# Kernel tuning notes

Measured on AMD Instinct MI355X. Metric: run time of the kernel, lower is better.

The kernel has to match this reference:

```python
import math
import jax
import jax.numpy as jnp
from jax import lax
import numpy as np

D_MODEL = 2048
BATCH = 4
SEQ = 4096
DEPTH = 2

GRID_W = 64
CTX_LEN = 256
N_MOD = 6
N_BRANCH = 3
BRANCH_W = D_MODEL // 2
ML_HEADS = 4
ML_DV = BRANCH_W // ML_HEADS
ML_DQK = ML_DV // 2
ML_CHUNK = 64
MLA_HEADS = 8
MLA_Q_LORA = 512
MLA_KV_LORA = 512
MLA_NOPE = 128
MLA_ROPE = 64
MLA_DV = BRANCH_W // MLA_HEADS
MLA_DQK = MLA_NOPE + MLA_ROPE
ATTN_BLOCK = 128
ROPE_THETA = 10000.0
S5_WIDTH = BRANCH_W
S5_GROUP = 16
S5_GROUPS = S5_WIDTH // S5_GROUP
S5_STATE = 64
D_FF = 4 * D_MODEL
EPS = 1e-6
NEG_BIG = -1e30
IN_SIZES = (ML_HEADS * ML_DQK, ML_HEADS * ML_DQK, ML_HEADS * ML_DV, ML_HEADS * ML_DV, 4 * ML_HEADS, MLA_Q_LORA, MLA_KV_LORA, MLA_ROPE, S5_WIDTH, N_BRANCH * D_MODEL)
D_IN = sum(IN_SIZES)


def rms_norm(x, g):
    xf = x.astype(jnp.float32)
    y = xf * lax.rsqrt(jnp.mean(xf * xf, axis=-1, keepdims=True) + EPS)
    return (y * g.astype(jnp.float32)).astype(x.dtype)


def modulate(h, shift, scale):
    return h * (1.0 + scale) + shift


def split_cols(z):
    bounds = np.cumsum(IN_SIZES)[:-1].tolist()
    return jnp.split(z, bounds, axis=-1)


def flip_time(a, direction, axis):
    return jnp.flip(a, axis=axis) if direction == 1 else a


def axial_rope_tables(n_tokens):
    rows = n_tokens // GRID_W
    row = jnp.repeat(jnp.arange(rows, dtype=jnp.float32), GRID_W)
    col = jnp.tile(jnp.arange(GRID_W, dtype=jnp.float32), rows)
    n_freq = MLA_ROPE // 4
    inv_freq = ROPE_THETA ** (-jnp.arange(n_freq, dtype=jnp.float32) / n_freq)
    ang_r = row[:, None] * inv_freq
    ang_c = col[:, None] * inv_freq
    return (jnp.cos(ang_r), jnp.sin(ang_r), jnp.cos(ang_c), jnp.sin(ang_c))


def rotate_half_pairs(x, cos, sin):
    m = x.shape[-1] // 2
    x1, x2 = x[..., :m], x[..., m:]
    c, s = cos[:, None, :], sin[:, None, :]
    return jnp.concatenate([x1 * c - x2 * s, x2 * c + x1 * s], axis=-1)


def axial_rope(x, rope):
    cos_r, sin_r, cos_c, sin_c = rope
    xf = x.astype(jnp.float32)
    half = MLA_ROPE // 2
    out = jnp.concatenate([rotate_half_pairs(xf[..., :half], cos_r, sin_r), rotate_half_pairs(xf[..., half:], cos_c, sin_c)], axis=-1)
    return out.astype(x.dtype)


def mlstm_prep(q, k, v, gates, gate_b):
    b, t, _ = q.shape

    def heads(a, dh):
        return a.reshape(b, t, ML_HEADS, dh).transpose(0, 2, 1, 3).astype(jnp.float32)

    qh = heads(q, ML_DQK) * (ML_DQK ** -0.5)
    kh = heads(k, ML_DQK)
    vh = heads(v, ML_DV)
    g = (gates.reshape(b, t, 4, ML_HEADS).astype(jnp.float32) + gate_b.astype(jnp.float32)).transpose(2, 0, 3, 1)
    log_gates = ((g[0], jax.nn.log_sigmoid(g[1])), (g[2], jax.nn.log_sigmoid(g[3])))
    return qh, kh, vh, log_gates


def mlstm_chunkwise(q, k, v, log_i, log_f, state):
    b, h, t, _ = q.shape
    nc = t // ML_CHUNK

    def chunks(a):
        return jnp.moveaxis(a.reshape(a.shape[:2] + (nc, ML_CHUNK) + a.shape[3:]), 2, 0)

    causal = jnp.tril(jnp.ones((ML_CHUNK, ML_CHUNK), dtype=bool))

    def step(carry, inp):
        c_mat, n_vec, m = carry
        qc, kc, vc, lic, lfc = inp
        cum_f = jnp.cumsum(lfc, axis=-1)
        log_w = jnp.where(causal, cum_f[..., :, None] - cum_f[..., None, :] + lic[..., None, :], NEG_BIG)
        log_inter = cum_f + m[..., None]
        m_t = jnp.maximum(log_inter, jnp.max(log_w, axis=-1))
        w_inter = jnp.exp(log_inter - m_t)
        s = jnp.einsum('bhtd,bhsd->bhts', qc, kc) * jnp.exp(log_w - m_t[..., None])
        num = w_inter[..., None] * jnp.einsum('bhtd,bhdv->bhtv', qc, c_mat) + jnp.einsum('bhts,bhsv->bhtv', s, vc)
        den = w_inter * jnp.einsum('bhtd,bhd->bht', qc, n_vec) + jnp.sum(s, axis=-1)
        h_out = num / jnp.maximum(jnp.abs(den), jnp.exp(-m_t))[..., None]
        log_to_end = cum_f[..., -1:] - cum_f + lic
        m_new = jnp.maximum(cum_f[..., -1] + m, jnp.max(log_to_end, axis=-1))
        decay = jnp.exp(cum_f[..., -1] + m - m_new)
        w_end = jnp.exp(log_to_end - m_new[..., None])
        c_mat = decay[..., None, None] * c_mat + jnp.einsum('bhs,bhsd,bhsv->bhdv', w_end, kc, vc)
        n_vec = decay[..., None] * n_vec + jnp.einsum('bhs,bhsd->bhd', w_end, kc)
        return (c_mat, n_vec, m_new), h_out

    state, hs = lax.scan(step, state, (chunks(q), chunks(k), chunks(v), chunks(log_i), chunks(log_f)))
    hs = jnp.moveaxis(hs, 0, 2).reshape(b, h, t, v.shape[-1])
    return hs, state


def mlstm_bidir(ctx_in, lat_in):
    qc, kc, vc, gc = ctx_in
    qx, kx, vx, gx = lat_in
    b = qx.shape[0]
    h_ctx = jnp.zeros(qc.shape[:3] + (ML_DV,), jnp.float32)
    h_lat = jnp.zeros(qx.shape[:3] + (ML_DV,), jnp.float32)
    for d in range(2):
        state0 = (jnp.zeros((b, ML_HEADS, ML_DQK, ML_DV), jnp.float32), jnp.zeros((b, ML_HEADS, ML_DQK), jnp.float32), jnp.zeros((b, ML_HEADS), jnp.float32))
        hc, state_ctx = mlstm_chunkwise(flip_time(qc, d, 2), flip_time(kc, d, 2), flip_time(vc, d, 2), flip_time(gc[d][0], d, 2), flip_time(gc[d][1], d, 2), state0)
        hx, _ = mlstm_chunkwise(flip_time(qx, d, 2), flip_time(kx, d, 2), flip_time(vx, d, 2), flip_time(gx[d][0], d, 2), flip_time(gx[d][1], d, 2), state_ctx)
        h_ctx = h_ctx + flip_time(hc, d, 2)
        h_lat = h_lat + flip_time(hx, d, 2)
    return h_ctx, h_lat


def mlstm_out(h, o, norm_g):
    b, _, t, _ = h.shape
    hn = rms_norm(h.transpose(0, 2, 1, 3), norm_g).reshape(b, t, ML_HEADS * ML_DV)
    return (hn * jax.nn.sigmoid(o.astype(jnp.float32))).astype(o.dtype)


def mla_qkv(q_a, kv_a, k_pe, qa_g, kva_g, w_uq, w_ukv, qn_g, kn_g, rope):
    b, t, _ = q_a.shape
    q = (rms_norm(q_a, qa_g) @ w_uq).reshape(b, t, MLA_HEADS, MLA_DQK)
    kv = (rms_norm(kv_a, kva_g) @ w_ukv).reshape(b, t, MLA_HEADS, MLA_NOPE + MLA_DV)
    k_pe = jnp.broadcast_to(k_pe[:, :, None, :], (b, t, MLA_HEADS, MLA_ROPE))
    k = jnp.concatenate([kv[..., :MLA_NOPE], k_pe], axis=-1)
    v = kv[..., MLA_NOPE:]
    q = rms_norm(q, qn_g)
    k = rms_norm(k, kn_g)
    if rope is not None:
        q = jnp.concatenate([q[..., :MLA_NOPE], axial_rope(q[..., MLA_NOPE:], rope)], axis=-1)
        k = jnp.concatenate([k[..., :MLA_NOPE], axial_rope(k[..., MLA_NOPE:], rope)], axis=-1)
    return q, k, v


def attend(q, k, v):
    s = jnp.einsum('bqhd,bkhd->bhqk', q, k).astype(jnp.float32) * (MLA_DQK ** -0.5)
    p = jax.nn.softmax(s, axis=-1).astype(v.dtype)
    return jnp.einsum('bhqk,bkhd->bqhd', p, v)


def latent_attention(q, k_ctx, v_ctx, k_lat, v_lat):
    k = jnp.concatenate([k_ctx, k_lat], axis=1)
    v = jnp.concatenate([v_ctx, v_lat], axis=1)
    b, t, h, d = q.shape
    nb = t // ATTN_BLOCK
    qb = jnp.moveaxis(q.reshape(b, nb, ATTN_BLOCK, h, d), 1, 0)
    out = lax.map(lambda qi: attend(qi, k, v), qb)
    return jnp.moveaxis(out, 0, 1).reshape(b, t, MLA_HEADS * MLA_DV)


def s5_discretize(a_re, a_im, log_dt, b_re, b_im):
    lam = lax.complex(jnp.minimum(a_re.astype(jnp.float32), -1e-4), a_im.astype(jnp.float32))
    dt = jnp.exp(log_dt.astype(jnp.float32))[:, None]
    lam_bar = jnp.exp(lam * dt)
    b_bar = ((lam_bar - 1.0) / lam)[..., None] * lax.complex(b_re.astype(jnp.float32), b_im.astype(jnp.float32))
    return lam_bar, b_bar


def ssm_combine(e1, e2):
    a1, b1 = e1
    a2, b2 = e2
    return a2 * a1, a2 * b1 + b2


def s5_states(u, lam_bar, b_bar, x0):
    bu = jnp.einsum('gnc,btgc->btgn', b_bar, u)
    bu = bu.at[:, 0].add(lam_bar * x0)
    a = jnp.broadcast_to(lam_bar, bu.shape)
    _, xs = lax.associative_scan(ssm_combine, (a, bu), axis=1)
    return xs


def s5_readout(xs, c_mat):
    return jnp.einsum('gcn,btgn->btgc', c_mat, xs).real


def s5_mixer(u_c, u_x, a_re, a_im, log_dt, b_re, b_im, c_re, c_im, d_skip, w_glu, b_glu, with_ctx_out):
    def grouped(u):
        return u.astype(jnp.float32).reshape(u.shape[0], u.shape[1], S5_GROUPS, S5_GROUP)

    uc, ux = grouped(u_c), grouped(u_x)
    dg = d_skip.astype(jnp.float32).reshape(S5_GROUPS, S5_GROUP)
    yx = dg * ux
    yc = dg * uc if with_ctx_out else None
    for d in range(2):
        lam_bar, b_bar = s5_discretize(a_re[d], a_im[d], log_dt[d], b_re[d], b_im[d])
        c_mat = lax.complex(c_re[d].astype(jnp.float32), c_im[d].astype(jnp.float32))
        x0 = jnp.zeros((uc.shape[0], S5_GROUPS, S5_STATE), jnp.complex64)
        xs_c = s5_states(flip_time(uc, d, 1), lam_bar, b_bar, x0)
        xs_x = s5_states(flip_time(ux, d, 1), lam_bar, b_bar, xs_c[:, -1])
        yx = yx + flip_time(s5_readout(xs_x, c_mat), d, 1)
        if with_ctx_out:
            yc = yc + flip_time(s5_readout(xs_c, c_mat), d, 1)

    def glu(y):
        g = jax.nn.gelu(y.reshape(y.shape[0], y.shape[1], S5_WIDTH)).astype(u_x.dtype)
        return g * jax.nn.sigmoid(g @ w_glu + b_glu)

    return glu(yx), (glu(yc) if with_ctx_out else None)


def merge_branches(branches, gate_pre, w_branch, w_out):
    stacked = jnp.stack(branches, axis=-2)
    b, t = stacked.shape[0], stacked.shape[1]
    gates = jax.nn.sigmoid(gate_pre.reshape(b, t, N_BRANCH, D_MODEL).astype(jnp.float32)).astype(stacked.dtype)
    proj = jnp.einsum('btrc,rcd->btrd', stacked, w_branch)
    return jnp.sum(gates * proj, axis=-2) @ w_out
# ... rest of the reference not shown
```

## Files before the change

kernel.hip:

```cpp
#include <hip/hip_runtime.h>
#include <hip/hip_cooperative_groups.h>
#include <cstdio>
#include <cstdint>
namespace cg = cooperative_groups;

typedef unsigned short bf16_t;
typedef short bf16x8 __attribute__((ext_vector_type(8)));
typedef float f32x4 __attribute__((ext_vector_type(4)));
typedef float f32x2 __attribute__((ext_vector_type(2)));
typedef unsigned u32x4 __attribute__((ext_vector_type(4)));
typedef unsigned u32x2 __attribute__((ext_vector_type(2)));
#define LAS __attribute__((address_space(3)))
#define GAS __attribute__((address_space(1)))

constexpr int DM = 2048, NB = 4, SEQ = 4096, CTXL = 256, NLAT = NB * SEQ, NCTX = NB * CTXL, MROWS = NLAT + NCTX;
constexpr int DIN = 11344, DFF = 8192;
constexpr int NZ1 = 4352;
constexpr int LDZ = 4096;
constexpr int ZQ = 0, ZK = 512, ZO = 1024, ZQA = 2048, ZKVA = 2560, ZU = 3072;
constexpr int NMISC = 80;
constexpr int MLCH = 128, MLNC = 34;
constexpr int S5NCH = 68, S5COLS = NB * S5NCH;
constexpr float EPS = 1e-6f;

// ... 524 lines not shown
        _Pragma("unroll") for (int k = 0; k < 4; ++k) { const int c = tid + 512 * k, r = c >> 4, cc = c & 15; *(u32x4*)(_b + (r * SP + cc * 8) * 2) = kreg[k]; } \
        { const int r = tid >> 4, cc = tid & 15; *(u32x4*)(_b + ((128 + r) * SP + cc * 8) * 2) = vreg; } \
        if (tid < 256) ((float*)(_b + 160 * SP * 2))[tid] = greg; } while (0)
    for (int u = vbid(); u < 256; u += lidx((int)gridDim.x)) {
        const int chain = u >> 3, slice = u & 7, dir = chain & 1, h = (chain >> 1) & 3, b = chain >> 3;
        const float bi = gin(a.in[lidx(I_MLGB)])[l * 16 + (dir * 2 + 0) * 4 + h], bf = gin(a.in[lidx(I_MLGB)])[l * 16 + (dir * 2 + 1) * 4 + h];
        const int i0 = 2 * lane, j0 = dir ? 127 - i0 : i0, j1 = dir ? 126 - i0 : i0 + 1;
        f32x4 acc[2] = {(f32x4){0.f, 0.f, 0.f, 0.f}, (f32x4){0.f, 0.f, 0.f, 0.f}};
        float nv = 0.f, m = 0.f;
        u32x4 kreg[4], vreg; float greg;
        __syncthreads();
        MLS_LOAD(0); __builtin_amdgcn_sched_barrier(0); MLS_STORE(0); __syncthreads();
#pragma unroll 1
        for (int ci = 0; ci < MLNC; ++ci) {
            const int row0 = MLS_ROW0(ci);
            if (ci + 1 < MLNC) MLS_LOAD(ci + 1);
            __builtin_amdgcn_sched_barrier(0);
            const unsigned char* cb_ = sbase + (ci & 1) * BUFB;
            const bf16_t* Ksh = (const bf16_t*)cb_; const bf16_t* Vsh = Ksh + 128 * SP; const float* gs = (const float*)(cb_ + 160 * SP * 2);
            const float li0 = gs[j0] + bi, li1 = gs[j1] + bi;
            const float lf0 = logsigmoidf_(gs[128 + j0] + bf), lf1 = logsigmoidf_(gs[128 + j1] + bf);
            const float S = scan_add_incl(lf0 + lf1, lane);
            const float G1 = S, G0 = S - lf1, a0 = li0 - G0, a1 = li1 - G1;
            const float pmx = scan_max_incl(fmaxf(a0, a1), lane);
            float prev = __shfl_up(pmx, 1); if (lane == 0) prev = -1e30f;
            const float pm0 = fmaxf(prev, a0), pm1 = pmx;
            const float Ftot = __shfl(S, 63), Ac = __shfl(pmx, 63);
            const float Mx = fmaxf(m, Ac), decay = __expf(m - Mx);
            asm volatile("s_waitcnt lgkmcnt(0)" ::: "memory");
            wsh[j0] = __expf(a0 - Mx); wsh[j1] = __expf(a1 - Mx);
            if (slice == 0 && w == 0) { const size_t o = (size_t)(dir * 4 + h) * MROWS + row0;
                MLG[o + j0] = G0; MLG[o + j1] = G1; MLG[(size_t)8 * MROWS + o + j0] = a0; MLG[(size_t)8 * MROWS + o + j1] = a1; MLG[(size_t)16 * MROWS + o + j0] = pm0; MLG[(size_t)16 * MROWS + o + j1] = pm1;
                if (lane == 0) MLM[chain * MLNC + ci] = m; }
            if (slice == 0 && q == 0) MLN[((size_t)chain * MLNC + ci) * 128 + 16 * w + cidx] = nv;
#pragma unroll
            for (int i = 0; i < 2; ++i)
#pragma unroll
                for (int r = 0; r < 4; ++r) Cst[(((size_t)chain * MLNC + ci) * 256 + slice * 32 + 16 * i + 4 * q + r) * 128 + 16 * w + cidx] = (bf16_t)(cvt_pk(acc[i][r], 0.f) & 0xffffu);
            asm volatile("s_waitcnt lgkmcnt(0)" ::: "memory");
            acc[0] *= decay; acc[1] *= decay;
            float nsum = 0.f;
#pragma unroll
            for (int ks = 0; ks < 4; ++ks) {
                const f32x4 w0 = *(const f32x4*)(wsh + 32 * ks + 8 * q), w1 = *(const f32x4*)(wsh + 32 * ks + 8 * q + 4);
                float kf[8]; unpack8(*(const bf16x8*)(Ksh + (16 * w + cidx) * SP + 32 * ks + 8 * q), kf);
#pragma unroll
                for (int e = 0; e < 4; ++e) { kf[e] *= w0[e]; kf[4 + e] *= w1[e]; nsum += kf[e] + kf[4 + e]; }
                const bf16x8 kb = pack8(kf);
#pragma unroll
                for (int i = 0; i < 2; ++i) acc[i] = mfma16(*(const bf16x8*)(Vsh + (16 * i + cidx) * SP + 32 * ks + 8 * q), kb, acc[i]);
            }
            nsum += __shfl_xor(nsum, 16); nsum += __shfl_xor(nsum, 32);
            nv = decay * nv + nsum;
            m = Ftot + Mx;
            __builtin_amdgcn_sched_barrier(0);
            if (ci + 1 < MLNC) MLS_STORE((ci + 1) & 1);
            __syncthreads();
        }
    }
#undef MLS_LOAD
#undef MLS_STORE
#undef MLS_ROW0
    __syncthreads();
}
__device__ __forceinline__ int s5_rowbase(int cc) { const int b = cc / S5NCH, ch = cc - b * S5NCH; const int r1 = NLAT + b * CTXL + ch * 64, r2 = b * SEQ + (ch - 4) * 64; return __builtin_amdgcn_readfirstlane(0) + ((ch < 4) ? r1 : r2); }
constexpr int UPITCH = 1032, XPITCH = 264;
__device__ __forceinline__ void s5_stage_u(const bf16_t* z1, bf16_t* Us, int g, int cb, int tid) {
    u32x4 tmp[4];
#pragma unroll
    for (int i = 0; i < 4; ++i) { const int c = tid + 512 * i, cc = c >> 7, j = (c >> 1) & 63, hf = c & 1;
        const int rowb = s5_rowbase(cb * 16 + cc);
        tmp[i] = *(const u32x4*)(z1 + (size_t)(rowb + j) * LDZ + ZU + g * 16 + 8 * hf); }
    __builtin_amdgcn_sched_barrier(0);
#pragma unroll
    for (int i = 0; i < 4; ++i) { const int c = tid + 512 * i, cc = c >> 7, j = (c >> 1) & 63, hf = c & 1;
        *(u32x4*)(Us + cc * UPITCH + j * 16 + 8 * hf) = tmp[i]; }
}
__device__ __forceinline__ void s5_pass1(unsigned char* ws, unsigned char* sm, int tid) {
    const int w = tid >> 6, lane = tid & 63, cidx = lane & 15, q = lane >> 4;
    const bf16_t* z1 = (const bf16_t*)(ws + O_Z1); const bf16_t* T1 = (const bf16_t*)(ws + O_T1); float* E = (float*)(ws + O_E);
    bf16_t* Us = (bf16_t*)sm;
    for (int u = vbid(); u < 64 * 17; u += lidx((int)gridDim.x)) {
        const int cb = u % 17, g = u / 17;
        __syncthreads();
        s5_stage_u(z1, Us, g, cb, tid);
        __syncthreads();
        f32x4 acc[2] = {(f32x4){0.f, 0.f, 0.f, 0.f}, (f32x4){0.f, 0.f, 0.f, 0.f}};
        const bf16_t* tp = T1 + (size_t)g * 256 * 1024 + (size_t)(2 * w) * 32 * 512 + lane * 8;
        const bf16_t* up = Us + cidx * UPITCH + 8 * q;
#pragma unroll 1
        for (int ks0 = 0; ks0 < 32; ks0 += 8) {
            bf16x8 af[8][2];
#pragma unroll
            for (int i = 0; i < 8; ++i) { af[i][0] = ldg8(tp + 512 * (ks0 + i)); af[i][1] = ldg8(tp + 32 * 512 + 512 * (ks0 + i)); }
            __builtin_amdgcn_sched_barrier(0);
#pragma unroll
            for (int i = 0; i < 8; ++i) { const bf16x8 bfr = *(const bf16x8*)(up + 32 * (ks0 + i)); acc[0] = mfma16(af[i][0], bfr, acc[0]); acc[1] = mfma16(af[i][1], bfr, acc[1]); }
            __builtin_amdgcn_sched_barrier(0);
        }
        const int cc = cb * 16 + cidx;
        *(f32x4*)(E + ((size_t)g * S5COLS + cc) * 256 + (w * 2) * 16 + 4 * q) = acc[0];
        *(f32x4*)(E + ((size_t)g * S5COLS + cc) * 256 + (w * 2 + 1) * 16 + 4 * q) = acc[1];
    }
    __syncthreads();
}
__device__ __forceinline__ void s5_scan(unsigned char* ws, int l, int tid) {
    const f32x2* lamp = (const f32x2*)(ws + O_LAMP) + (size_t)l * 64 * 2 * 65 * 64; const float* E = (const float*)(ws + O_E); bf16_t* X = (bf16_t*)(ws + O_X);
    for (int idx = lidx((int)blockIdx.x) * 512 + tid; idx < 64 * 4 * 2 * 64; idx += lidx((int)gridDim.x) * 512) {
        const int n = idx & 63, dir = (idx >> 6) & 1, b = (idx >> 7) & 3, g = idx >> 9;
        const f32x2 l64 = lamp[((g * 2 + dir) * 65 + 64) * 64 + n];
        float xr = 0.f, xi = 0.f;
#pragma unroll 1
        for (int s0 = 0; s0 < S5NCH; s0 += 17) {
            f32x2 ev[17];
#pragma unroll
            for (int k = 0; k < 17; ++k) { const int step = s0 + k, ch = dir == 0 ? step : (step < 4 ? 3 - step : 71 - step);
                ev[k] = *(const f32x2*)(E + ((size_t)g * S5COLS + b * S5NCH + ch) * 256 + dir * 128 + 2 * n); }
            __builtin_amdgcn_sched_barrier(0);
#pragma unroll
            for (int k = 0; k < 17; ++k) { const int step = s0 + k, ch = dir == 0 ? step : (step < 4 ? 3 - step : 71 - step);
                const size_t o = ((size_t)g * S5COLS + b * S5NCH + ch) * 256 + dir * 128 + 2 * n;
                *(unsigned*)(X + o) = cvt_pk(xr, xi);
                const float nr = l64.x * xr - l64.y * xi + ev[k].x, ni = l64.x * xi + l64.y * xr + ev[k].y; xr = nr; xi = ni; }
        }
    }
}
__device__ __forceinline__ float gelu_tanh(float x) { const float u = 0.7978845608028654f * (x + 0.044715f * x * x * x); return 0.5f * x * (1.f + tanhf(u)); }
__device__ __forceinline__ void s5_pass2(unsigned char* ws, unsigned char* sm, int tid) {
    const int w = tid >> 6, lane = tid & 63, cidx = lane & 15, q = lane >> 4;
    const bf16_t* z1 = (const bf16_t*)(ws + O_Z1); const bf16_t* T2 = (const bf16_t*)(ws + O_T2); const bf16_t* KC = (const bf16_t*)(ws + O_KC); const bf16_t* X = (const bf16_t*)(ws + O_X);
    bf16_t* Gs = (bf16_t*)(ws + O_GS);
    bf16_t* Us = (bf16_t*)sm; bf16_t* Xs = Us + 16 * UPITCH; bf16_t* KCs = Xs + 16 * XPITCH;
    for (int u = vbid(); u < 64 * 17; u += lidx((int)gridDim.x)) {
        const int cb = u % 17, g = u / 17;
        __syncthreads();
        s5_stage_u(z1, Us, g, cb, tid);
        { u32x4 kt[8]; const int cc = tid >> 5, part = tid & 31; const u32x4 xt = *(const u32x4*)(X + ((size_t)g * S5COLS + cb * 16 + cc) * 256 + part * 8);
#pragma unroll
          for (int i = 0; i < 8; ++i) { const int c = tid + 512 * i; kt[i] = *(const u32x4*)(KC + (size_t)g * 128 * 256 + c * 8); }
          __builtin_amdgcn_sched_barrier(0);
          *(u32x4*)(Xs + cc * XPITCH + part * 8) = xt;
#pragma unroll
          for (int i = 0; i < 8; ++i) { const int c = tid + 512 * i; *(u32x4*)(KCs + c * 8) = kt[i]; } }
        __syncthreads();
        f32x4 acc[8];
#pragma unroll
        for (int i = 0; i < 8; ++i) acc[i] = (f32x4){0.f, 0.f, 0.f, 0.f};
        const bf16_t* kp = KCs + (63 - (q >> 1) + 8 * w) * 256 + cidx * 16 + 8 * (q & 1);
        const bf16_t* up = Us + cidx * UPITCH + 8 * q;
#pragma unroll 4
        for (int ks = 0; ks < 32; ++ks) {
            const bf16x8 bfr = *(const bf16x8*)(up + 32 * ks);
#pragma unroll
            for (int tb = 0; tb < 8; ++tb) acc[tb] = mfma16(*(const bf16x8*)(kp + (tb - 2 * ks) * 256), bfr, acc[tb]);
        }
        const bf16_t* xp = Xs + cidx * XPITCH + 8 * q;
        const bf16_t* tp = T2 + (size_t)g * 1024 * 256 + (size_t)(8 * w) * 8 * 512 + lane * 8;
#pragma unroll 1
        for (int ks0 = 0; ks0 < 8; ks0 += 2) {
            bf16x8 af[2][8];
#pragma unroll
            for (int i = 0; i < 2; ++i)
#pragma unroll
                for (int tb = 0; tb < 8; ++tb) af[i][tb] = ldg8(tp + (size_t)tb * 8 * 512 + 512 * (ks0 + i));
            __builtin_amdgcn_sched_barrier(0);
#pragma unroll
            for (int i = 0; i < 2; ++i) { const bf16x8 bfr = *(const bf16x8*)(xp + 32 * (ks0 + i));
#pragma unroll
                for (int tb = 0; tb < 8; ++tb) acc[tb] = mfma16(af[i][tb], bfr, acc[tb]); }
            __builtin_amdgcn_sched_barrier(0);
        }
        const int rowb = s5_rowbase(cb * 16 + cidx);
#pragma unroll
        for (int tb = 0; tb < 8; ++tb) { u32x2 o; o.x = cvt_pk(gelu_tanh(acc[tb][0]), gelu_tanh(acc[tb][1])); o.y = cvt_pk(gelu_tanh(acc[tb][2]), gelu_tanh(acc[tb][3]));
            *(u32x2*)(Gs + (size_t)(rowb + 8 * w + tb) * 1024 + g * 16 + 4 * q) = o; }
    }
    __syncthreads();
}
__device__ __forceinline__ void qk_prep(const Args& a, unsigned char* ws, int l, int gw, int NGW, int lane) {
    const int h = lane >> 3, sub = lane & 7;
    const float* misc = (const float*)(ws + O_MISC);
    for (int it = gw; it < MROWS * 2; it += NGW) {
        const int row = it >> 1, which = it & 1;
        bf16_t* p = (bf16_t*)(ws + (which ? O_K : O_Q)) + (size_t)row * 1536 + h * 192 + 8 * sub;
        const float* gn = (which ? gin(a.in[lidx(I_KNG)]) : gin(a.in[lidx(I_QNG)])) + l * 192 + 8 * sub;
        float v[3][8];
        unpack8(*(const bf16x8*)p, v[0]); unpack8(*(const bf16x8*)(p + 64), v[1]);
        if (which) { const f32x4 k0 = *(const f32x4*)(misc + (size_t)row * NMISC + 8 * sub), k1 = *(const f32x4*)(misc + (size_t)row * NMISC + 8 * sub + 4);
#pragma unroll
            for (int e = 0; e < 4; ++e) { v[2][e] = k0[e]; v[2][4 + e] = k1[e]; } }
        else unpack8(*(const bf16x8*)(p + 128), v[2]);
        float s = 0.f;
#pragma unroll
        for (int j = 0; j < 3; ++j)
#pragma unroll
            for (int e = 0; e < 8; ++e) s += v[j][e] * v[j][e];
        s += __shfl_xor(s, 1); s += __shfl_xor(s, 2); s += __shfl_xor(s, 4);
        const float rs = rsqrtf(s * (1.f / 192.f) + EPS);
#pragma unroll
        for (int j = 0; j < 3; ++j)
#pragma unroll
            for (int e = 0; e < 8; ++e) v[j][e] = v[j][e] * rs * gn[64 * j + e];
        if (row < NLAT) {
            const int t = row & (SEQ - 1);
            const int pos = (sub >> 2) ? (t & 63) : (t >> 6);
            const f32x2* rp = (const f32x2*)(ws + O_ROPE) + pos * 16 + 8 * (sub & 1);
            f32x2 cs8[8];
#pragma unroll
            for (int e = 0; e < 8; ++e) cs8[e] = rp[e];
#pragma unroll
            for (int e = 0; e < 8; ++e) {
                const float partner = __shfl_xor(v[2][e], 2);
                v[2][e] = (sub & 2) ? (v[2][e] * cs8[e].x + partner * cs8[e].y) : (v[2][e] * cs8[e].x - partner * cs8[e].y);
            }
        }
        *(bf16x8*)p = pack8(v[0]); *(bf16x8*)(p + 64) = pack8(v[1]); *(bf16x8*)(p + 128) = pack8(v[2]);
    }
}

__device__ __forceinline__ void ml_out_pass(const Args& a, unsigned char* ws, unsigned char* sm, int l, bool with_ctx, int tid) {
    const int w = tid >> 6, lane = tid & 63, cidx = lane & 15, q = lane >> 4;
    const bf16_t* z1 = (const bf16_t*)(ws + O_Z1); const bf16_t* KVt = (const bf16_t*)(ws + O_KVT); const bf16_t* Cst = (const bf16_t*)(ws + O_BR + BRSZ);
    const float* MLG = (const float*)(ws + O_MLG); const float* MLN = (const float*)(ws + O_MLN); const float* MLM = (const float*)(ws + O_MLM);
    bf16_t* BRa = (bf16_t*)(ws + O_BR);
    constexpr int KP = 136;
    bf16_t* Ks = (bf16_t*)sm; float* As = (float*)(sm + 128 * KP * 2);
    const float scale = 0.08838834764831845f;
    for (int u = vbid(); u < 4 * 4 * MLNC; u += lidx((int)gridDim.x)) {
        const int oc = u % MLNC, h = (u / MLNC) & 3, b = u / (4 * MLNC);
        if (!with_ctx && oc < 2) continue;
        const int row0 = oc < 2 ? NLAT + b * CTXL + oc * MLCH : b * SEQ + (oc - 2) * MLCH;
        const int rb = w, t = 16 * rb + cidx;
        __syncthreads();
        { u32x4 kt[4];
#pragma unroll
          for (int i = 0; i < 4; ++i) { const int c = tid + 512 * i, r = c >> 4, cc = c & 15; kt[i] = *(const u32x4*)(z1 + (size_t)(row0 + r) * LDZ + ZK + h * 128 + cc * 8); }
          float av = 0.f; if (tid < 256) av = MLG[(size_t)(8 + (tid >> 7) * 4 + h) * MROWS + row0 + (tid & 127)];
          __builtin_amdgcn_sched_barrier(0);
#pragma unroll
          for (int i = 0; i < 4; ++i) { const int c = tid + 512 * i, r = c >> 4, cc = c & 15; *(u32x4*)(Ks + r * KP + cc * 8) = kt[i]; }
          if (tid < 256) As[tid] = av; }
        bf16x8 qf[4];
#pragma unroll
        for (int ks = 0; ks < 4; ++ks) qf[ks] = ldg8(z1 + (size_t)(row0 + t) * LDZ + ZQ + h * 128 + 32 * ks + 8 * q);
        __syncthreads();
        bf16x8 pf[2][4]; float inv2[2], wsc2[2];
#pragma unroll
        for (int dir = 0; dir < 2; ++dir) {
            const int chain = (b * 4 + h) * 2 + dir, ci = dir == 0 ? oc : (oc < 2 ? 1 - oc : 35 - oc);
            const float mc = MLM[chain * MLNC + ci];
            const float* Gp = MLG + (size_t)(dir * 4 + h) * MROWS + row0; const float* pp = Gp + (size_t)16 * MROWS;
            const float Gt = Gp[t], Mt = fmaxf(mc, pp[t]);
            f32x4 nq[4][2];
            { const float* np = MLN + ((size_t)chain * MLNC + ci) * 128 + 8 * q;
// ... 195 lines not shown
}


#define XB_TMO      128
#define XB_XCNT(j)  (256  + 64 * (j))
#define XB_XSUB(j)  (1280 + 64 * (j))
#define XB_XGEN(j)  (2304 + 64 * (j))
#define XB_TOP      3328
#define XB_TOPGEN   3392
#define XCD_BAR_WORDS 3456
#define XB_SPIN_CAP (1u << 18)
__device__ __forceinline__ unsigned xb_ld(unsigned* p)              { return __hip_atomic_load(p, __ATOMIC_RELAXED, __HIP_MEMORY_SCOPE_AGENT); }
__device__ __forceinline__ unsigned xb_add(unsigned* p, unsigned v) { return __hip_atomic_fetch_add(p, v, __ATOMIC_RELAXED, __HIP_MEMORY_SCOPE_AGENT); }
__device__ __forceinline__ unsigned xb_xcc_id() { return (unsigned)__builtin_amdgcn_s_getreg((3 << 11) | 20) & 0xFu; }
#define XB_SPIN(cond, bar) do { unsigned _sp = 0; while (cond) { __builtin_amdgcn_s_sleep(1); \
    if ((++_sp & 255u) == 0u) { if (xb_ld(&(bar)[XB_TMO])) break; if (_sp > XB_SPIN_CAP) { atomicAdd(&(bar)[XB_TMO], 1u); break; } } } } while (0)
struct XcdBarrier { unsigned* bar; unsigned x; volatile LAS unsigned* st; };
__device__ __forceinline__ XcdBarrier xcd_barrier_post(unsigned* bar, volatile LAS unsigned* st) {
    XcdBarrier b; b.bar = bar; b.x = xb_xcc_id(); b.st = st;
    if (threadIdx.x == 0) (void)xb_add(&bar[XB_XCNT(b.x)], 1u);
    return b;
}
__device__ __forceinline__ void xcd_barrier_complete(unsigned* bar, unsigned x, unsigned& nloc, unsigned& nx) {
    const unsigned G = gridDim.x * gridDim.y * gridDim.z;
    unsigned sum, cnt, mine, sp = 0u;
    for (;;) {
        sum = 0u; cnt = 0u; mine = 0u;
#pragma unroll
        for (unsigned j = 0; j < 16; ++j) { const unsigned c = xb_ld(&bar[XB_XCNT(j)]); sum += c; cnt += (c > 0u) ? 1u : 0u; mine = (j == x) ? c : mine; }
        if (sum == G) break;
        __builtin_amdgcn_s_sleep(1);
        if ((++sp & 255u) == 0u) { if (xb_ld(&bar[XB_TMO])) break; if (sp > XB_SPIN_CAP) { atomicAdd(&bar[XB_TMO], 1u); break; } }
    }
    nloc = mine > 0u ? mine : 1u; nx = cnt > 0u ? cnt : 1u;
}
__device__ __forceinline__ void xcd_barrier(const XcdBarrier& b) {
    asm volatile("s_waitcnt vmcnt(0)" ::: "memory");
    __syncthreads();
    if (threadIdx.x == 0) {
        unsigned* bar = b.bar;
        __builtin_amdgcn_s_waitcnt(0);
        unsigned nloc = b.st[0], nx = b.st[1];
        if (nloc == 0u) { xcd_barrier_complete(bar, b.x, nloc, nx); b.st[0] = nloc; b.st[1] = nx; }
        const unsigned old = xb_add(&bar[XB_XSUB(b.x)], 1u);
        const unsigned gen = old / nloc;
        if (old + 1u == (gen + 1u) * nloc) {
            __builtin_amdgcn_fence(__ATOMIC_RELEASE, "agent");
            asm volatile("s_waitcnt vmcnt(0)" ::: "memory");
            const unsigned og = xb_add(&bar[XB_TOP], 1u);
            const unsigned tg = og / nx;
            if (og + 1u == (tg + 1u) * nx) xb_add(&bar[XB_TOPGEN], 1u);
            else XB_SPIN(xb_ld(&bar[XB_TOPGEN]) == tg, bar);
            __builtin_amdgcn_fence(__ATOMIC_ACQUIRE, "agent");
            xb_add(&bar[XB_XGEN(b.x)], 1u);
            asm volatile("s_waitcnt vmcnt(0)" ::: "memory");
        } else {
            XB_SPIN(xb_ld(&bar[XB_XGEN(b.x)]) == gen, bar);
            __builtin_amdgcn_fence(__ATOMIC_ACQUIRE, "agent");
            asm volatile("s_waitcnt vmcnt(0)" ::: "memory");
        }
    }
    __syncthreads();
}

constexpr int LDS_BYTES = 147456;
constexpr int NPHASE = 25;
constexpr int PROBE_LO = -1, PROBE_HI = -1, PROBE_SUB = 7;
__global__ void __launch_bounds__(512, 2) mega(Args a) {
    extern __shared__ __attribute__((aligned(16))) unsigned char lds[];
    cg::grid_group grid = cg::this_grid();
    const int NGW = lidx((int)gridDim.x) * 8;
#define tid (ltid())
#define lane (ltid() & 63)
#define gw ((int)(lidx((int)blockIdx.x) * 8 + (ltid() >> 6)))
unsigned char* const wsraw_ = (unsigned char*)a.ws;
#define ws (lptr(a.ws))
    LAS unsigned char* ldsl = (LAS unsigned char*)lds;
    const int lo = a.ph_lo, hi = a.ph_hi;
#define IN(p) ((p) >= lo && (p) < hi)
    volatile LAS unsigned* xst = (volatile LAS unsigned*)(ldsl + LDS_BYTES - 64);
    if (threadIdx.x < 2) xst[threadIdx.x] = 0u;
    __syncthreads();
    const XcdBarrier xbar = xcd_barrier_post((unsigned*)(wsraw_ + O_BARW) + a.bar_region * 4096, xst);
#define SEAM(p) do { if ((p) + 1 < hi) { (void)xbar; grid.sync(); } } while (0)
    if (IN(0)) { phase0(a, ws, (float*)lds, tid); SEAM(0); }
    const int G = lidx((int)gridDim.x), cb = lidx((int)blockIdx.x);
    float* outl = (float*)a.out; float* outc = (float*)(ws + O_CTXX);
#pragma unroll 1
    for (int l = 0; l < 2; ++l) {
        const int P = 1 + 12 * l;
        const bool wctx = (l == 0);
        const int Mlate = wctx ? MROWS : NLAT;
        const float* xl = l == 0 ? gin(a.in[lidx(I_X)]) : outl; const float* xc = l == 0 ? gin(a.in[lidx(I_CTX)]) : outc;
        const float* modl = (const float*)(ws + O_MOD) + (size_t)l * 5 * 12288;
        const bf16_t* HX = (const bf16_t*)(ws + O_HX); const bf16_t* Z1 = (const bf16_t*)(ws + O_Z1);
        if (IN(P + 0)) { phaseA(a, ws, lds, l, xl, xc, tid, (l == 0 || G <= 64) ? 0 : 2, 0, G); SEAM(P + 0); }
        if (IN(P + 1)) {
            { pg8::Gemm g{HX, (const bf16_t*)(ws + O_WZ1), DM, DM, DM, 0, 0}; pg8::Order<1> S; S.init(MROWS, NZ1, G, cb);
              pg8::Epi<FZ1> E{{(bf16_t*)(ws + O_Z1), (float*)(ws + O_MISC), (const float*)(ws + O_BIAS)}};
#ifndef NO_G0
            pg8::gemm_phase(ldsl, g, S, E);
#endif
 }
            { pg8::Gemm g{(const bf16_t*)(ws + O_WKV), HX, DM, DM, DM, 0, 0}; pg8::Order<1> S; S.init(1536, MROWS, G, cb);
              pg8::Epi<FRowBias> E{{(bf16_t*)(ws + O_KVT), MROWS, (const float*)(ws + O_BIAS) + 4352}};
#ifndef NO_G1
            pg8::gemm_phase(ldsl, g, S, E);
#endif
 }
            SEAM(P + 1);
        }
        if (IN(P + 2)) { if (a.sub & 1) mla_norm(a, ws, l, gw, NGW, lane); if (a.sub & 2) s5_pass1(ws, lds, tid); if (a.sub & 4) ml_state_pass(a, ws, (float*)lds, l, tid); SEAM(P + 2); }
        if (IN(P + 3)) {
            { pg8::Gemm g{Z1 + ZQA, (const bf16_t*)(ws + O_WUQ), LDZ, 512, 512, 0, 0}; pg8::Order<1> S; S.init(MROWS, 1536, G, cb);
              pg8::Epi<FPlain> E{{(bf16_t*)(ws + O_Q), 1536}};
#ifndef NO_G2
            pg8::gemm_phase(ldsl, g, S, E);
#endif
 }
            { pg8::Gemm g{Z1 + ZKVA, (const bf16_t*)(ws + O_WUKVK), LDZ, 512, 512, 0, 0}; pg8::Order<1> S; S.init(MROWS, 1024, G, cb);
              pg8::Epi<FKn> E{{(bf16_t*)(ws + O_K)}};
#ifndef NO_G3
            pg8::gemm_phase(ldsl, g, S, E);
#endif
 }
            { pg8::Gemm g{(const bf16_t*)(ws + O_WUKVV), Z1 + ZKVA, 512, LDZ, 512, 0, 0}; pg8::Order<1> S; S.init(1024, MROWS, G, cb);
              pg8::Epi<FRowBias> E{{(bf16_t*)(ws + O_VTA), MROWS, nullptr}};
#ifndef NO_G4
            pg8::gemm_phase(ldsl, g, S, E);
#endif
 }
            s5_scan(ws, l, tid);
            SEAM(P + 3);
        }
        if (IN(P + 4)) { if (a.sub & 1) qk_prep(a, ws, l, gw, NGW, lane); if (a.sub & 2) s5_pass2(ws, lds, tid); if (a.sub & 4) ml_out_pass(a, ws, lds, l, wctx, tid); SEAM(P + 4); }
        if (IN(P + 5)) {
            attn_phase(ws, lds, wctx, tid);
            { pg8::Gemm g{(const bf16_t*)(ws + O_GS), (const bf16_t*)(ws + O_WGLU), 1024, 1024, 1024, 0, 0}; pg8::Order<1> S; S.init(Mlate, 1024, G, cb);
              pg8::Epi<FGlu> E{{(bf16_t*)(ws + O_BR + 2 * BRSZ), (const bf16_t*)(ws + O_GS), gin(a.in[lidx(I_BGLU)]) + l * 1024}};
#ifndef NO_G5
            pg8::gemm_phase(ldsl, g, S, E);
#endif
 }
            SEAM(P + 5);
        }
        if (IN(P + 6)) {
            pg8::Gemm g{HX, (const bf16_t*)(ws + O_WG), DM, DM, DM, 0, 0}; pg8::Order<1> S; S.init(Mlate, 6144, G, cb);
            pg8::Epi<FGate> E{{(bf16_t*)(ws + O_GATES), (const float*)(ws + O_BIAS) + 4352 + 1536}};
#ifndef NO_G6
            pg8::gemm_phase(ldsl, g, S, E);
#endif

            SEAM(P + 6);
        }
        if (IN(P + 7)) {
            pg8::Gemm g{(const bf16_t*)(ws + O_BR), (const bf16_t*)(ws + O_WBR), 1024, 1024, 1024, (size_t)MROWS * 1024, (size_t)2048 * 1024}; pg8::Order<3> S; S.init(Mlate, DM, G, cb);
            pg8::Epi<FMerge> E{{(bf16_t*)(ws + O_HX), (const bf16_t*)(ws + O_GATES)}};
#ifndef NO_G7
            pg8::gemm_phase(ldsl, g, S, E);
#endif

            SEAM(P + 7);
        }
        if (IN(P + 8)) {
            pg8::Gemm g{HX, (const bf16_t*)(ws + O_WOUT), DM, DM, DM, 0, 0}; pg8::Order<1> S; S.init(Mlate, DM, G, cb);
            pg8::Epi<FResid> E{{xl, xc, outl, outc, modl, 2}};
#ifndef NO_G8
// ... 57 lines not shown
```

Baseline: 7.501 ms.

## Double-buffer S5 pass global loads and use XCD-local barrier between phases

The S5 pass1 and pass2 loops now prefetch T1/T2 fragments into two register buffers, and the first chunk is issued before LDS staging and the first barrier, so global loads overlap MFMA work. Separately, every phase seam after phase 0 now uses a custom hierarchical XCD barrier instead of the cooperative-groups grid.sync. The goal is to hide load latency and cut the cost of grid-wide synchronization, at the cost of higher register pressure and reliance on a custom barrier being correct.

```diff
diff --git a/kernel.hip b/kernel.hip
--- a/kernel.hip
+++ b/kernel.hip
@@ -630,22 +630,25 @@
     bf16_t* Us = (bf16_t*)sm;
     for (int u = vbid(); u < 64 * 17; u += lidx((int)gridDim.x)) {
         const int cb = u % 17, g = u / 17;
+        const bf16_t* tp = T1 + (size_t)g * 256 * 1024 + (size_t)(2 * w) * 32 * 512 + lane * 8;
+        const bf16_t* up = Us + cidx * UPITCH + 8 * q;
+        bf16x8 fa[8][2], fb[8][2];
+#define P1_LOAD(dst, ks0_) do { _Pragma("unroll") for (int i = 0; i < 8; ++i) { dst[i][0] = ldg8(tp + 512 * ((ks0_) + i)); dst[i][1] = ldg8(tp + 32 * 512 + 512 * ((ks0_) + i)); } } while (0)
+#define P1_COMP(src, ks0_) do { _Pragma("unroll") for (int i = 0; i < 8; ++i) { const bf16x8 bfr = *(const bf16x8*)(up + 32 * ((ks0_) + i)); acc[0] = mfma16(src[i][0], bfr, acc[0]); acc[1] = mfma16(src[i][1], bfr, acc[1]); } } while (0)
         __syncthreads();
+        P1_LOAD(fa, 0);
         s5_stage_u(z1, Us, g, cb, tid);
         __syncthreads();
         f32x4 acc[2] = {(f32x4){0.f, 0.f, 0.f, 0.f}, (f32x4){0.f, 0.f, 0.f, 0.f}};
-        const bf16_t* tp = T1 + (size_t)g * 256 * 1024 + (size_t)(2 * w) * 32 * 512 + lane * 8;
-        const bf16_t* up = Us + cidx * UPITCH + 8 * q;
-#pragma unroll 1
-        for (int ks0 = 0; ks0 < 32; ks0 += 8) {
-            bf16x8 af[8][2];
-#pragma unroll
-            for (int i = 0; i < 8; ++i) { af[i][0] = ldg8(tp + 512 * (ks0 + i)); af[i][1] = ldg8(tp + 32 * 512 + 512 * (ks0 + i)); }
-            __builtin_amdgcn_sched_barrier(0);
-#pragma unroll
-            for (int i = 0; i < 8; ++i) { const bf16x8 bfr = *(const bf16x8*)(up + 32 * (ks0 + i)); acc[0] = mfma16(af[i][0], bfr, acc[0]); acc[1] = mfma16(af[i][1], bfr, acc[1]); }
-            __builtin_amdgcn_sched_barrier(0);
-        }
+        P1_LOAD(fb, 8); __builtin_amdgcn_sched_barrier(0);
+        P1_COMP(fa, 0); __builtin_amdgcn_sched_barrier(0);
+        P1_LOAD(fa, 16); __builtin_amdgcn_sched_barrier(0);
+        P1_COMP(fb, 8); __builtin_amdgcn_sched_barrier(0);
+        P1_LOAD(fb, 24); __builtin_amdgcn_sched_barrier(0);
+        P1_COMP(fa, 16); __builtin_amdgcn_sched_barrier(0);
+        P1_COMP(fb, 24); __builtin_amdgcn_sched_barrier(0);
+#undef P1_LOAD
+#undef P1_COMP
         const int cc = cb * 16 + cidx;
         *(f32x4*)(E + ((size_t)g * S5COLS + cc) * 256 + (w * 2) * 16 + 4 * q) = acc[0];
         *(f32x4*)(E + ((size_t)g * S5COLS + cc) * 256 + (w * 2 + 1) * 16 + 4 * q) = acc[1];
@@ -681,7 +684,14 @@
     bf16_t* Us = (bf16_t*)sm; bf16_t* Xs = Us + 16 * UPITCH; bf16_t* KCs = Xs + 16 * XPITCH;
     for (int u = vbid(); u < 64 * 17; u += lidx((int)gridDim.x)) {
         const int cb = u % 17, g = u / 17;
+        const bf16_t* xp = Xs + cidx * XPITCH + 8 * q;
+        const bf16_t* tp = T2 + (size_t)g * 1024 * 256 + (size_t)(8 * w) * 8 * 512 + lane * 8;
+        bf16x8 fa[2][8], fb[2][8];
+#define P2_LOAD(dst, ks0_) do { _Pragma("unroll") for (int i = 0; i < 2; ++i) _Pragma("unroll") for (int tb = 0; tb < 8; ++tb) dst[i][tb] = ldg8(tp + (size_t)tb * 8 * 512 + 512 * ((ks0_) + i)); } while (0)
+#define P2_COMP(src, ks0_) do { _Pragma("unroll") for (int i = 0; i < 2; ++i) { const bf16x8 bfr = *(const bf16x8*)(xp + 32 * ((ks0_) + i)); \
+            _Pragma("unroll") for (int tb = 0; tb < 8; ++tb) acc[tb] = mfma16(src[i][tb], bfr, acc[tb]); } } while (0)
         __syncthreads();
+        P2_LOAD(fa, 0);
         s5_stage_u(z1, Us, g, cb, tid);
         { u32x4 kt[8]; const int cc = tid >> 5, part = tid & 31; const u32x4 xt = *(const u32x4*)(X + ((size_t)g * S5COLS + cb * 16 + cc) * 256 + part * 8);
 #pragma unroll
@@ -702,22 +712,16 @@
 #pragma unroll
             for (int tb = 0; tb < 8; ++tb) acc[tb] = mfma16(*(const bf16x8*)(kp + (tb - 2 * ks) * 256), bfr, acc[tb]);
         }
-        const bf16_t* xp = Xs + cidx * XPITCH + 8 * q;
-        const bf16_t* tp = T2 + (size_t)g * 1024 * 256 + (size_t)(8 * w) * 8 * 512 + lane * 8;
-#pragma unroll 1
-        for (int ks0 = 0; ks0 < 8; ks0 += 2) {
-            bf16x8 af[2][8];
-#pragma unroll
-            for (int i = 0; i < 2; ++i)
-#pragma unroll
-                for (int tb = 0; tb < 8; ++tb) af[i][tb] = ldg8(tp + (size_t)tb * 8 * 512 + 512 * (ks0 + i));
-            __builtin_amdgcn_sched_barrier(0);
-#pragma unroll
-            for (int i = 0; i < 2; ++i) { const bf16x8 bfr = *(const bf16x8*)(xp + 32 * (ks0 + i));
-#pragma unroll
-                for (int tb = 0; tb < 8; ++tb) acc[tb] = mfma16(af[i][tb], bfr, acc[tb]); }
-            __builtin_amdgcn_sched_barrier(0);
-        }
+        __builtin_amdgcn_sched_barrier(0);
+        P2_LOAD(fb, 2); __builtin_amdgcn_sched_barrier(0);
+        P2_COMP(fa, 0); __builtin_amdgcn_sched_barrier(0);
+        P2_LOAD(fa, 4); __builtin_amdgcn_sched_barrier(0);
+        P2_COMP(fb, 2); __builtin_amdgcn_sched_barrier(0);
+        P2_LOAD(fb, 6); __builtin_amdgcn_sched_barrier(0);
+        P2_COMP(fa, 4); __builtin_amdgcn_sched_barrier(0);
+        P2_COMP(fb, 6); __builtin_amdgcn_sched_barrier(0);
+#undef P2_LOAD
+#undef P2_COMP
         const int rowb = s5_rowbase(cb * 16 + cidx);
 #pragma unroll
         for (int tb = 0; tb < 8; ++tb) { u32x2 o; o.x = cvt_pk(gelu_tanh(acc[tb][0]), gelu_tanh(acc[tb][1])); o.y = cvt_pk(gelu_tanh(acc[tb][2]), gelu_tanh(acc[tb][3]));
@@ -1079,7 +1083,7 @@
     if (threadIdx.x < 2) xst[threadIdx.x] = 0u;
     __syncthreads();
     const XcdBarrier xbar = xcd_barrier_post((unsigned*)(wsraw_ + O_BARW) + a.bar_region * 4096, xst);
-#define SEAM(p) do { if ((p) + 1 < hi) { (void)xbar; grid.sync(); } } while (0)
+#define SEAM(p) do { if ((p) + 1 < hi) { if ((p) == 0) grid.sync(); else xcd_barrier(xbar); } } while (0)
     if (IN(0)) { phase0(a, ws, (float*)lds, tid); SEAM(0); }
     const int G = lidx((int)gridDim.x), cb = lidx((int)blockIdx.x);
     float* outl = (float*)a.out; float* outc = (float*)(ws + O_CTXX);
```

Measured after the change: 7.148 ms. 4.7% less time.
